# Kernel optimization log

Measured on AMD Instinct MI355X. Metric: run time of the kernel, lower is better.

Reference implementation:

```python
"""Hybrid streaming-encoder trunk: DEPTH layers of a macaron hybrid block.

Each layer (pre-RMSNorm, plain residual adds):
  x = x + 1/2 * SwiGLU_1(RMSNorm(x))
  h = RMSNorm(x); z = h @ w_in   (single combined projection, columns partitioned)
     head group A (16 channel blocks, width 1024): Griffin recurrent branch
        gelu(gate) * RG-LRU(causal depthwise conv4(x_branch))
     head group B (8 heads x 128, width 1024): chunked attention, chunk 64,
        each chunk attends to itself + previous 8 chunks (gathered 9-chunk band),
        learned per-head relative-position bias on clipped distance
     y = concat(RMSNorm_A(yA), RMSNorm_B(yB)) @ w_out ; x = x + y
  x = x + 1/2 * SwiGLU_2(RMSNorm(x))
Final RMSNorm.

Input x: (BATCH, SEQ, D_MODEL) float32. Output: (BATCH, SEQ, D_MODEL).
Per-layer parameters are stacked along a leading DEPTH axis.
"""
import jax, jax.numpy as jnp
from jax import lax
import numpy as np

D_MODEL = 2048
BATCH = 16
SEQ = 2048
DEPTH = 2

CHUNK = 64
LEFT_CHUNKS = 8
BAND_CHUNKS = LEFT_CHUNKS + 1
D_MIX = D_MODEL
D_LRU = D_MIX // 2
LRU_HEADS = 16
LRU_BLOCK = D_LRU // LRU_HEADS
CONV_WIDTH = 4
LRU_C = 8.0
D_ATT = D_MIX - D_LRU
ATT_HEADS = 8
HEAD_DIM = D_ATT // ATT_HEADS
MAX_REL = 128
N_REL = 2 * MAX_REL + 1
D_FF = 5632
D_IN = 2 * D_LRU + 3 * D_ATT
EPS = 1e-6
NEG_INF = -1e30


def rmsnorm(x, g):
    xf = x.astype(jnp.float32)
    y = xf * lax.rsqrt(jnp.mean(xf * xf, axis=-1, keepdims=True) + EPS)
    return (y * g.astype(jnp.float32)).astype(x.dtype)


def swiglu(h, w_gate, w_up, w_down):
    return (jax.nn.silu(h @ w_gate) * (h @ w_up)) @ w_down


def causal_dwconv(x, w, b):
    s = x.shape[1]
    xp = jnp.pad(x, ((0, 0), (CONV_WIDTH - 1, 0), (0, 0)))
    y = b
    for k in range(CONV_WIDTH):
        y = y + xp[:, k:k + s] * w[k]
    return y


def block_diag_linear(x, w, b):
    bsz, s, _ = x.shape
    xh = x.reshape(bsz, s, LRU_HEADS, LRU_BLOCK)
    return jnp.einsum('bshi,hij->bshj', xh, w).reshape(bsz, s, D_LRU) + b


def _lin_rec_combine(e1, e2):
    a1, b1 = e1
    a2, b2 = e2
    return a1 * a2, a2 * b1 + b2


def rg_lru(x, w_a, b_a, w_x, b_x, lam):
    r = jax.nn.sigmoid(block_diag_linear(x, w_a, b_a)).astype(jnp.float32)
    i = jax.nn.sigmoid(block_diag_linear(x, w_x, b_x)).astype(jnp.float32)
    log_a = -LRU_C * r * jax.nn.softplus(-lam.astype(jnp.float32))
    a = jnp.exp(log_a)
    mult = jnp.sqrt(-jnp.expm1(2.0 * log_a))
    u = mult * i * x.astype(jnp.float32)
    _, h = lax.associative_scan(_lin_rec_combine, (a, u), axis=1)
    return h.astype(x.dtype)


def chunk_attention(q, k, v, rel_table):
    bsz, s, _ = q.shape
    nc = s // CHUNK
    q = q.reshape(bsz, nc, CHUNK, ATT_HEADS, HEAD_DIM)
    k = k.reshape(bsz, nc, CHUNK, ATT_HEADS, HEAD_DIM)
    v = v.reshape(bsz, nc, CHUNK, ATT_HEADS, HEAD_DIM)
    pad = ((0, 0), (LEFT_CHUNKS, 0), (0, 0), (0, 0), (0, 0))
    kp = jnp.pad(k, pad)
    vp = jnp.pad(v, pad)
    band_idx = np.arange(nc)[:, None] + np.arange(BAND_CHUNKS)[None, :]
    nk = BAND_CHUNKS * CHUNK
    kb = kp[:, band_idx].reshape(bsz, nc, nk, ATT_HEADS, HEAD_DIM)
    vb = vp[:, band_idx].reshape(bsz, nc, nk, ATT_HEADS, HEAD_DIM)
    scores = jnp.einsum('bcqhd,bckhd->bhcqk', q, kb).astype(jnp.float32) * (HEAD_DIM ** -0.5)
    key_off = (np.arange(BAND_CHUNKS)[:, None] * CHUNK - LEFT_CHUNKS * CHUNK
               + np.arange(CHUNK)[None, :]).reshape(-1)
    rel = key_off[None, :] - np.arange(CHUNK)[:, None]
    rel_idx = np.clip(rel, -MAX_REL, MAX_REL) + MAX_REL
    bias = rel_table[:, rel_idx].astype(jnp.float32)
    valid = (np.arange(nc)[:, None] - LEFT_CHUNKS + np.arange(BAND_CHUNKS)[None, :]) >= 0
    valid = np.repeat(valid, CHUNK, axis=1)
    scores = scores + bias[None, :, None]
    scores = jnp.where(valid[None, None, :, None, :], scores, NEG_INF)
    p = jax.nn.softmax(scores, axis=-1).astype(v.dtype)
    o = jnp.einsum('bhcqk,bckhd->bcqhd', p, vb)
    return o.reshape(bsz, s, D_ATT)


def setup_inputs(seed: int = 0) -> dict:
    key = jax.random.key(seed)
    ks = jax.random.split(key, 24)
    f32 = jnp.float32

    def nrm(k, shape, fan_in):
        return jax.random.normal(k, shape, f32) * (fan_in ** -0.5)

    def gain(k, shape):
        return 1.0 + 0.02 * jax.random.normal(k, shape, f32)

    u = jax.random.uniform(ks[13], (DEPTH, D_LRU), f32, 0.9, 0.999)
    sig = u ** (1.0 / LRU_C)
    lam = jnp.log(sig) - jnp.log1p(-sig)
    return {
        "x": jax.random.normal(ks[0], (BATCH, SEQ, D_MODEL), f32),
        "ffn1_norm": gain(ks[1], (DEPTH, D_MODEL)),
        "ffn1_w_gate": nrm(ks[2], (DEPTH, D_MODEL, D_FF), D_MODEL),
        "ffn1_w_up": nrm(ks[3], (DEPTH, D_MODEL, D_FF), D_MODEL),
        "ffn1_w_down": nrm(ks[4], (DEPTH, D_FF, D_MODEL), D_FF),
        "mix_norm": gain(ks[5], (DEPTH, D_MODEL)),
        "w_in": nrm(ks[6], (DEPTH, D_MODEL, D_IN), D_MODEL),
        "conv_w": nrm(ks[7], (DEPTH, CONV_WIDTH, D_LRU), CONV_WIDTH),
        "conv_b": 0.01 * jax.random.normal(ks[8], (DEPTH, D_LRU), f32),
        "lru_gate_a_w": nrm(ks[9], (DEPTH, LRU_HEADS, LRU_BLOCK, LRU_BLOCK), LRU_BLOCK),
        "lru_gate_a_b": 0.01 * jax.random.normal(ks[10], (DEPTH, D_LRU), f32),
        "lru_gate_x_w": nrm(ks[11], (DEPTH, LRU_HEADS, LRU_BLOCK, LRU_BLOCK), LRU_BLOCK),
        "lru_gate_x_b": 0.01 * jax.random.normal(ks[12], (DEPTH, D_LRU), f32),
        "lru_lambda": lam,
        "rel_bias": 0.1 * jax.random.normal(ks[14], (DEPTH, ATT_HEADS, N_REL), f32),
        "lru_out_norm": gain(ks[15], (DEPTH, D_LRU)),
        "att_out_norm": gain(ks[16], (DEPTH, D_ATT)),
        "w_out": nrm(ks[17], (DEPTH, D_MIX, D_MODEL), D_MIX),
        "ffn2_norm": gain(ks[18], (DEPTH, D_MODEL)),
        "ffn2_w_gate": nrm(ks[19], (DEPTH, D_MODEL, D_FF), D_MODEL),
        "ffn2_w_up": nrm(ks[20], (DEPTH, D_MODEL, D_FF), D_MODEL),
        "ffn2_w_down": nrm(ks[21], (DEPTH, D_FF, D_MODEL), D_FF),
        "final_norm": gain(ks[22], (D_MODEL,)),
    }


def reference(x, ffn1_norm, ffn1_w_gate, ffn1_w_up, ffn1_w_down, mix_norm, w_in,
              conv_w, conv_b, lru_gate_a_w, lru_gate_a_b, lru_gate_x_w, lru_gate_x_b,
              lru_lambda, rel_bias, lru_out_norm, att_out_norm, w_out,
              ffn2_norm, ffn2_w_gate, ffn2_w_up, ffn2_w_down, final_norm):
    splits = [D_LRU, 2 * D_LRU, 2 * D_LRU + D_ATT, 2 * D_LRU + 2 * D_ATT]
    for l in range(DEPTH):
        h = rmsnorm(x, ffn1_norm[l])
        x = x + 0.5 * swiglu(h, ffn1_w_gate[l], ffn1_w_up[l], ffn1_w_down[l])
        h = rmsnorm(x, mix_norm[l])
        z = h @ w_in[l]
        xl, gl, q, k, v = jnp.split(z, splits, axis=-1)
        xl = causal_dwconv(xl, conv_w[l], conv_b[l])
        y_lru = rg_lru(xl, lru_gate_a_w[l], lru_gate_a_b[l], lru_gate_x_w[l],
                       lru_gate_x_b[l], lru_lambda[l]) * jax.nn.gelu(gl)
        y_att = chunk_attention(q, k, v, rel_bias[l])
        y = jnp.concatenate([rmsnorm(y_lru, lru_out_norm[l]),
                             rmsnorm(y_att, att_out_norm[l])], axis=-1)
        x = x + y @ w_out[l]
        h = rmsnorm(x, ffn2_norm[l])
        x = x + 0.5 * swiglu(h, ffn2_w_gate[l], ffn2_w_up[l], ffn2_w_down[l])
    return rmsnorm(x, final_norm)
```

## Files before the change

kernel.hip:

```cpp
#include <hip/hip_runtime.h>
#include <hip/hip_cooperative_groups.h>
#include <cstdio>
#include <cstdint>
namespace cg = cooperative_groups;

#define LAS __attribute__((address_space(3)))
#define LAUNDER(v) asm volatile("" : "+v"(v))
typedef unsigned short bf16_t;
typedef short bf16x8 __attribute__((ext_vector_type(8)));
typedef float f32x4 __attribute__((ext_vector_type(4)));
typedef float f32x2 __attribute__((ext_vector_type(2)));
typedef unsigned u32x4 __attribute__((ext_vector_type(4)));
typedef unsigned u32x2 __attribute__((ext_vector_type(2)));

constexpr int NB = 16, SEQ = 2048, M = NB * SEQ, D = 2048, FF = 5632, DIN = 5120, DL = 1024, NH = 8, HD = 128, NREL = 257, DEPTH = 2;
constexpr int ZLD = 3072;
constexpr float EPS = 1e-6f;
constexpr float LOG2E = 1.4426950408889634f;

constexpr size_t MiB = 1u << 20;
constexpr size_t SZ_WGU = (size_t)2 * FF * D * 2, SZ_WD = (size_t)D * FF * 2, SZ_WIN = (size_t)DIN * D * 2, SZ_WOUT = (size_t)D * D * 2;
constexpr size_t OFF_WGU1 = 0, OFF_WD1 = OFF_WGU1 + SZ_WGU, OFF_WIN = OFF_WD1 + SZ_WD, OFF_WOUT = OFF_WIN + SZ_WIN, OFF_WGU2 = OFF_WOUT + SZ_WOUT, OFF_WD2 = OFF_WGU2 + SZ_WGU;
constexpr size_t LAYER_W = OFF_WD2 + SZ_WD;
static_assert(LAYER_W == 160 * MiB, "weights per layer");
constexpr size_t WS_BIG = 2 * LAYER_W;
constexpr size_t WS_VT = WS_BIG + (size_t)M * ZLD * 2;
constexpr size_t WS_KH = WS_VT + (size_t)M * 1024 * 2;
constexpr size_t WS_H = WS_BIG + 352 * MiB;
constexpr size_t WS_H2 = WS_H + 128 * MiB;
constexpr size_t WS_SSQ = WS_H2 + 128 * MiB;
constexpr size_t WS_YP = WS_SSQ + 8 * MiB;
constexpr size_t WS_CTL = WS_YP + 4 * MiB;
constexpr size_t CTL_BYTES = 16384;
constexpr size_t WS_END = WS_CTL + 1 * MiB;
static_assert((size_t)M * FF * 2 == 352 * MiB, "hidden size");

constexpr int NWAVES = 8, NTHREADS = 512;
constexpr int LDS_BYTES = 147456;

__device__ __forceinline__ unsigned cvt_pk_bf16(float lo, float hi) { unsigned r; asm volatile("v_cvt_pk_bf16_f32 %0, %1, %2" : "=v"(r) : "v"(lo), "v"(hi)); return r; }
__device__ __forceinline__ float bf_lo(unsigned u) { return __uint_as_float(u << 16); }
__device__ __forceinline__ float bf_hi(unsigned u) { return __uint_as_float(u & 0xffff0000u); }
__device__ __forceinline__ float fast_exp2(float x) { return __builtin_amdgcn_exp2f(x); }
__device__ __forceinline__ float fast_rcp(float x) { return __builtin_amdgcn_rcpf(x); }
__device__ __forceinline__ float sigmoidf_(float x) { return fast_rcp(1.0f + fast_exp2(-LOG2E * x)); }

namespace pg8 {
constexpr int BM = 256, BK = 64, HALF = 128, HTB = HALF * BK * 2, STAGE_BYTES = 8 * HTB, NXCD = 8, WGM = 4;
__host__ __device__ __forceinline__ int lds_byte(int r, int c) { const int st = (r >> 4) * 2 + (c >> 5), rr = r & 15, cc = c & 31, ob = rr * 64 + cc * 2; return st * 1024 + (ob ^ (((ob >> 9) & 1) << 5)); }
__host__ __device__ __forceinline__ void stage_rc(int b, int& R, int& C) { const int st = b / 1024, sb = b % 1024, swz = sb ^ (((sb >> 9) & 1) << 5); R = (st >> 1) * 16 + swz / 64; C = (st & 1) * 32 + (swz % 64) / 2; }
__host__ __device__ __forceinline__ int perm32(int rho) { const int n = rho >> 4, i = rho & 15; return 8 * (i >> 2) + 4 * n + (i & 3); }

struct Unit { int pm, pn; };
struct Gemm { const bf16_t* A; const bf16_t* Bt; int M, N, K; };

struct StaticOrder {
    int nM, nN, nwg, G, c;
    __host__ __device__ void init(int M_, int N_, int G_, int c_) { nM = M_ / BM; nN = N_ / BM; nwg = nM * nN; G = G_; c = c_; }
    __host__ __device__ bool next(int i, Unit& u) const {
        const long L = (long)i * G + c; if (L >= nwg) return false;
        int wgid = (int)L; { const int q = nwg / NXCD, r = nwg % NXCD, xcd = wgid % NXCD, off = wgid / NXCD; wgid = (xcd < r ? xcd * (q + 1) : r * (q + 1) + (xcd - r) * q) + off; }
        const int nig = WGM * nN, gid = wgid / nig, fm = gid * WGM, gsz = (nM - fm) < WGM ? (nM - fm) : WGM;
        u.pm = fm + ((wgid % nig) % gsz); u.pn = (wgid % nig) / gsz; return true;
    }
    __device__ __forceinline__ void a_ready(const Unit&) const {}
    __device__ __forceinline__ void done(const Unit&) const {}
};


constexpr int LDS_RS = 131072 + 1024, LDS_RSPM = 131072 + 2048 + 64, LDS_SSP = 131072 + 4096;
__device__ __forceinline__ void rs_panel(LAS unsigned char* lds, const float* ssq, int pm) {
    volatile LAS int* pmL = (volatile LAS int*)(lds + LDS_RSPM); LAS float* rsL = (LAS float*)(lds + LDS_RS);
    if (pmL[0] != pm) {
        asm volatile("s_waitcnt lgkmcnt(0)" ::: "memory"); __builtin_amdgcn_s_barrier();
        const int t = threadIdx.x;
        if (t < 256) { const f32x4* pp = (const f32x4*)(ssq + (size_t)(pm * 256 + t) * 8); const f32x4 pa = pp[0], pb = pp[1];
            rsL[t] = __builtin_amdgcn_rsqf((((pa.x + pa.y) + (pa.z + pa.w)) + ((pb.x + pb.y) + (pb.z + pb.w))) * (1.0f / D) + EPS); }
        if (t == 0) pmL[0] = pm;
        asm volatile("s_waitcnt vmcnt(0) lgkmcnt(0)" ::: "memory"); __builtin_amdgcn_s_barrier();
    }
}
struct EpiSwiGLU {
    static constexpr bool PERM = true, AFTER_DRAIN = false, MIDK = false;
    bf16_t* O; int ldc; const float* ssq; LAS unsigned char* lds;
    __device__ __forceinline__ void operator()(const f32x4 (&acc)[2][2][4][2], const Unit& u, int wr, int wc, int fr, int fq) const {
        rs_panel(lds, ssq, u.pm);
        const LAS float* rsL = (const LAS float*)(lds + LDS_RS) + wr * 64 + fr;
        const int row0 = u.pm * BM + wr * 64 + fr; const int col0 = u.pn * HALF + wc * 32 + 8 * fq;
#pragma unroll
        for (int ai = 0; ai < 2; ++ai)
#pragma unroll
            for (int m = 0; m < 4; ++m) {
                bf16_t* rowp = O + (size_t)(row0 + ai * HALF + m * 16) * ldc + col0;
                const float rs = rsL[ai * HALF + m * 16];
                const float c1 = -LOG2E * rs, rs2 = rs * rs;
                float v[8];
#pragma unroll
                for (int n = 0; n < 2; ++n)
#pragma unroll
                    for (int hh = 0; hh < 2; ++hh) {
                        const f32x2 a2 = (f32x2){acc[ai][0][m][n][2 * hh], acc[ai][0][m][n][2 * hh + 1]}, b2 = (f32x2){acc[ai][1][m][n][2 * hh], acc[ai][1][m][n][2 * hh + 1]};
                        const f32x2 t2 = a2 * c1;
                        f32x2 d2; d2.x = fast_exp2(t2.x); d2.y = fast_exp2(t2.y); d2 = d2 + 1.0f;
                        f32x2 s2; s2.x = fast_rcp(d2.x); s2.y = fast_rcp(d2.y);
                        const f32x2 v2 = (a2 * b2) * (s2 * rs2);
                        v[n * 4 + 2 * hh] = v2.x; v[n * 4 + 2 * hh + 1] = v2.y; }
                u32x4 w; w.x = cvt_pk_bf16(v[0], v[1]); w.y = cvt_pk_bf16(v[2], v[3]); w.z = cvt_pk_bf16(v[4], v[5]); w.w = cvt_pk_bf16(v[6], v[7]);
                *(u32x4*)rowp = w;
            }
    }
};
template <bool HALFSC> struct EpiResid {
    static constexpr bool PERM = false, AFTER_DRAIN = false, MIDK = false;
    bf16_t* xb; float* ssq_part; LAS unsigned char* lds;
    __device__ __forceinline__ void operator()(const f32x4 (&acc)[2][2][4][2], const Unit& u, int wr, int wc, int fr, int fq) const {
        const float scale_ = HALFSC ? 0.5f : 1.0f; bf16_t* const xb_ = xb; float* const ssq_ = ssq_part;
        LAS float* pl = (LAS float*)(lds + LDS_SSP);
        const int col0 = u.pn * BM + wc * 32 + 4 * fq;
        const size_t base = (size_t)(u.pm * BM + wr * 64 + fr) * D + col0;
        u32x2 r[2][2][2][2];
#define ER_LOAD(buf, bb) do { _Pragma("unroll") for (int mm = 0; mm < 2; ++mm) _Pragma("unroll") for (int bj = 0; bj < 2; ++bj) _Pragma("unroll") for (int n = 0; n < 2; ++n) \
            r[buf][mm][bj][n] = *(const u32x2*)(xb_ + base + (size_t)(((bb) >> 1) * HALF + (((bb) & 1) * 2 + mm) * 16) * D + bj * HALF + n * 16); } while (0)
        ER_LOAD(0, 0);
#pragma unroll
        for (int bb = 0; bb < 4; ++bb) {
            if (bb < 3) ER_LOAD((bb + 1) & 1, bb + 1);
            const int ai = bb >> 1;
#pragma unroll
            for (int mm = 0; mm < 2; ++mm) { const int m = (bb & 1) * 2 + mm; const int rowl = ai * HALF + m * 16; const size_t off = base + (size_t)rowl * D; float ssum = 0.f;
#pragma unroll
                for (int bj = 0; bj < 2; ++bj)
#pragma unroll
                    for (int n = 0; n < 2; ++n) { const u32x2 rr = r[bb & 1][mm][bj][n]; const f32x4 a = acc[ai][bj][m][n];
                        const float o0 = bf_lo(rr.x) + a.x * scale_, o1 = bf_hi(rr.x) + a.y * scale_, o2 = bf_lo(rr.y) + a.z * scale_, o3 = bf_hi(rr.y) + a.w * scale_;
                        u32x2 w; w.x = cvt_pk_bf16(o0, o1); w.y = cvt_pk_bf16(o2, o3); *(u32x2*)(xb_ + off + bj * HALF + n * 16) = w;
                        ssum += (o0 * o0 + o1 * o1) + (o2 * o2 + o3 * o3); }
                ssum += __shfl_xor(ssum, 16); ssum += __shfl_xor(ssum, 32);
                if (fq == 0) pl[(rowl + wr * 64 + fr) * 4 + wc] = ssum;
            }
        }
#undef ER_LOAD
        asm volatile("s_waitcnt lgkmcnt(0)" ::: "memory"); __builtin_amdgcn_s_barrier();
        const int t = threadIdx.x;
        if (t < 256) { const f32x4 p = *(const LAS f32x4*)(pl + t * 4); ssq_[(size_t)(u.pm * BM + t) * 8 + u.pn] = (p.x + p.y) + (p.z + p.w); }
    }
};
constexpr int LDS_RS2 = 131072 + 8192, LDS_RS2PM = 131072 + 8192 + 2048 + 64;
__device__ __forceinline__ void rs2_panel(LAS unsigned char* lds, const float* yp, int pm) {
    volatile LAS int* pmL = (volatile LAS int*)(lds + LDS_RS2PM); LAS f32x2* rsL = (LAS f32x2*)(lds + LDS_RS2);
    if (pmL[0] != pm) {
        asm volatile("s_waitcnt lgkmcnt(0)" ::: "memory"); __builtin_amdgcn_s_barrier();
        const int t = threadIdx.x;
        if (t < 256) { const f32x4* pp = (const f32x4*)(yp + (size_t)(pm * 256 + t) * 24);
            const f32x4 a0 = pp[0], a1 = pp[1], a2 = pp[2], a3 = pp[3], b0 = pp[4], b1 = pp[5];
            const float sl = (((a0.x + a0.y) + (a0.z + a0.w)) + ((a1.x + a1.y) + (a1.z + a1.w))) + (((a2.x + a2.y) + (a2.z + a2.w)) + ((a3.x + a3.y) + (a3.z + a3.w)));
            const float sa = ((b0.x + b0.y) + (b0.z + b0.w)) + ((b1.x + b1.y) + (b1.z + b1.w));
            const float va = sa * (1.0f / 1024.f) + EPS, vl = sl * (1.0f / 1024.f) + EPS;
            rsL[t] = (f32x2){__builtin_amdgcn_rsqf(va), __builtin_amdgcn_rsqf(vl) * sqrtf(va)}; }
        if (t == 0) pmL[0] = pm;
        asm volatile("s_waitcnt vmcnt(0) lgkmcnt(0)" ::: "memory"); __builtin_amdgcn_s_barrier();
    }
}
struct EpiResidY {
    static constexpr bool PERM = false, AFTER_DRAIN = false, MIDK = true;
    bf16_t* xb; float* ssq_part; const float* yp; LAS unsigned char* lds;
    __device__ __forceinline__ void prep(const Unit& u) const { rs2_panel(lds, yp, u.pm); }
    __device__ __forceinline__ void mid(f32x4 (&acc)[2][2][4][2], const Unit& u, int wr, int wc, int fr, int fq) const {
        const LAS f32x2* rsL = (const LAS f32x2*)(lds + LDS_RS2) + wr * 64 + fr;
#pragma unroll
        for (int ai = 0; ai < 2; ++ai)
#pragma unroll
            for (int m = 0; m < 4; ++m) { const float q = rsL[ai * HALF + m * 16].y;
#pragma unroll
                for (int bj = 0; bj < 2; ++bj)
#pragma unroll
                    for (int n = 0; n < 2; ++n) acc[ai][bj][m][n] = acc[ai][bj][m][n] * q; }
    }
    __device__ __forceinline__ void operator()(const f32x4 (&acc)[2][2][4][2], const Unit& u, int wr, int wc, int fr, int fq) const {
        bf16_t* const xb_ = xb; float* const ssq_ = ssq_part;
        LAS float* pl = (LAS float*)(lds + LDS_SSP);
        const LAS f32x2* rsL = (const LAS f32x2*)(lds + LDS_RS2) + wr * 64 + fr;
        const int col0 = u.pn * BM + wc * 32 + 4 * fq;
        const size_t base = (size_t)(u.pm * BM + wr * 64 + fr) * D + col0;
        u32x2 r[2][2][2][2];
#define ER_LOAD(buf, bb) do { _Pragma("unroll") for (int mm = 0; mm < 2; ++mm) _Pragma("unroll") for (int bj = 0; bj < 2; ++bj) _Pragma("unroll") for (int n = 0; n < 2; ++n) \
            r[buf][mm][bj][n] = *(const u32x2*)(xb_ + base + (size_t)(((bb) >> 1) * HALF + (((bb) & 1) * 2 + mm) * 16) * D + bj * HALF + n * 16); } while (0)
        ER_LOAD(0, 0);
#pragma unroll
        for (int bb = 0; bb < 4; ++bb) {
            if (bb < 3) ER_LOAD((bb + 1) & 1, bb + 1);
            const int ai = bb >> 1;
#pragma unroll
            for (int mm = 0; mm < 2; ++mm) { const int m = (bb & 1) * 2 + mm; const int rowl = ai * HALF + m * 16; const size_t off = base + (size_t)rowl * D; float ssum = 0.f;
                const float scale_ = rsL[rowl].x;
#pragma unroll
                for (int bj = 0; bj < 2; ++bj)
#pragma unroll
                    for (int n = 0; n < 2; ++n) { const u32x2 rr = r[bb & 1][mm][bj][n]; const f32x4 a = acc[ai][bj][m][n];
                        const float o0 = bf_lo(rr.x) + a.x * scale_, o1 = bf_hi(rr.x) + a.y * scale_, o2 = bf_lo(rr.y) + a.z * scale_, o3 = bf_hi(rr.y) + a.w * scale_;
                        u32x2 w; w.x = cvt_pk_bf16(o0, o1); w.y = cvt_pk_bf16(o2, o3); *(u32x2*)(xb_ + off + bj * HALF + n * 16) = w;
                        ssum += (o0 * o0 + o1 * o1) + (o2 * o2 + o3 * o3); }
                ssum += __shfl_xor(ssum, 16); ssum += __shfl_xor(ssum, 32);
                if (fq == 0) pl[(rowl + wr * 64 + fr) * 4 + wc] = ssum;
            }
        }
#undef ER_LOAD
        asm volatile("s_waitcnt lgkmcnt(0)" ::: "memory"); __builtin_amdgcn_s_barrier();
        const int t = threadIdx.x;
        if (t < 256) { const f32x4 p = *(const LAS f32x4*)(pl + t * 4); ssq_[(size_t)(u.pm * BM + t) * 8 + u.pn] = (p.x + p.y) + (p.z + p.w); }
    }
};
struct EpiZ {
    static constexpr bool PERM = true, AFTER_DRAIN = false, MIDK = false;
    bf16_t* Z; bf16_t* Vt; bf16_t* Kh; const float* ssq; LAS unsigned char* lds;
    __device__ __forceinline__ void operator()(const f32x4 (&acc)[2][2][4][2], const Unit& u, int wr, int wc, int fr, int fq) const {
        rs_panel(lds, ssq, u.pm);
        float rs[2][4];
        { const LAS float* rsL = (const LAS float*)(lds + LDS_RS) + wr * 64 + fr;
#pragma unroll
          for (int ai = 0; ai < 2; ++ai)
#pragma unroll
            for (int m = 0; m < 4; ++m) rs[ai][m] = rsL[ai * HALF + m * 16]; }
        if (u.pn >= 12 && u.pn < 16) {
            const int b = (u.pm * BM) / SEQ; const int s0 = (u.pm * BM) % SEQ + wr * 64 + fr;
#pragma unroll
            for (int bj = 0; bj < 2; ++bj) {
                const int head = (u.pn - 12) * 2 + bj;
                bf16_t* hb = Kh + ((size_t)(b * NH + head) * SEQ + s0) * HD + wc * 32 + 8 * fq;
#pragma unroll
                for (int ai = 0; ai < 2; ++ai)
#pragma unroll
                    for (int m = 0; m < 4; ++m) { const f32x4 v0 = acc[ai][bj][m][0] * rs[ai][m], v1 = acc[ai][bj][m][1] * rs[ai][m];
                        u32x4 w; w.x = cvt_pk_bf16(v0[0], v0[1]); w.y = cvt_pk_bf16(v0[2], v0[3]); w.z = cvt_pk_bf16(v1[0], v1[1]); w.w = cvt_pk_bf16(v1[2], v1[3]);
                        *(u32x4*)(hb + (size_t)(ai * HALF + m * 16) * HD) = w; }
            }
        } else if (u.pn < 12) {
            const int row0 = u.pm * BM + wr * 64 + fr; const int col0 = u.pn * BM + wc * 32 + 8 * fq;
#pragma unroll
            for (int ai = 0; ai < 2; ++ai)
#pragma unroll
                for (int m = 0; m < 4; ++m) {
                    bf16_t* rowp = Z + (size_t)(row0 + ai * HALF + m * 16) * ZLD + col0;
#pragma unroll
                    for (int bj = 0; bj < 2; ++bj) { const f32x4 v0 = acc[ai][bj][m][0] * rs[ai][m], v1 = acc[ai][bj][m][1] * rs[ai][m];
                        u32x4 w; w.x = cvt_pk_bf16(v0[0], v0[1]); w.y = cvt_pk_bf16(v0[2], v0[3]); w.z = cvt_pk_bf16(v1[0], v1[1]); w.w = cvt_pk_bf16(v1[2], v1[3]);
                        *(u32x4*)(rowp + bj * HALF) = w; }
                }
        } else {
            const int b = (u.pm * BM) / SEQ; const int s0 = (u.pm * BM) % SEQ + wr * 64 + fr;
#pragma unroll
            for (int bj = 0; bj < 2; ++bj) {
                const int head = (u.pn - 16) * 2 + bj;
                bf16_t* hb = Vt + ((size_t)(b * NH + head) * HD + wc * 32 + 8 * fq) * SEQ + s0;
#pragma unroll
                for (int ai = 0; ai < 2; ++ai)
#pragma unroll
                    for (int m = 0; m < 4; ++m)
#pragma unroll
                        for (int n = 0; n < 2; ++n)
#pragma unroll
                            for (int i = 0; i < 4; ++i) {
                                const unsigned w = cvt_pk_bf16(acc[ai][bj][m][n][i] * rs[ai][m], 0.f);
                                hb[(size_t)(4 * n + i) * SEQ + ai * HALF + m * 16] = (bf16_t)(w & 0xffffu);
                            }
            }
        }
    }
};

template <class Epi, class Sched, bool ALIGN_EPI = false, bool SP2 = false>
__device__ __forceinline__ void gemm_phase(LAS unsigned char* lds, const Gemm g, const Sched& S, const Epi& E) {
    int tid_l = threadIdx.x; LAUNDER(tid_l);
    const int tid = tid_l, wid = __builtin_amdgcn_readfirstlane(tid >> 6), lane = tid & 63, wr = wid >> 2, wc = wid & 3, fr = lane & 15, fq = lane >> 4;
    const int K = g.K, nt = K / BK;
    unsigned voffA[2], voffB[2];
#pragma unroll
    for (int i = 0; i < 2; ++i) { int R, C; stage_rc(tid * 16 + i * 8192, R, C); const int Rb = Epi::PERM ? ((R & ~31) + perm32(R & 31)) : R;
        voffA[i] = (unsigned)(R * K + C) * 2u; voffB[i] = (unsigned)(Rb * K + C) * 2u; }
    const size_t kstep = (size_t)(BK * 2);
    const size_t hstep = (size_t)HALF * K * 2;
    const size_t tstep = 2 * hstep;
    const unsigned ldsw = (unsigned)wid * 1024u;
    const int aoff = lds_byte(wr * 64 + fr, fq * 8), boff = lds_byte(wc * 32 + fr, fq * 8);
#define PG8_SA(b, h) (((b) * 2 + (h)) * HTB)
#define PG8_SB(b, h) ((4 + (b) * 2 + (h)) * HTB)
#define PG8_STAGE(bufoff, gbase, voff) do { _Pragma("unroll") for (int _i = 0; _i < 2; ++_i) \
        __builtin_amdgcn_global_load_lds((const unsigned*)((const char*)(gbase) + (voff)[_i]), (LAS unsigned*)(lds + (bufoff) + ldsw + _i * 8192), 16, 0, 0); } while (0)
#define PG8_LDA(dst, b, h) do { _Pragma("unroll") for (int m = 0; m < 4; ++m) _Pragma("unroll") for (int k = 0; k < 2; ++k) dst[m][k] = *(const LAS bf16x8*)(lds + PG8_SA(b, h) + aoff + m * 2048 + k * 1024); } while (0)
#define PG8_LDB(dst, b, h) do { _Pragma("unroll") for (int n = 0; n < 2; ++n) _Pragma("unroll") for (int k = 0; k < 2; ++k) dst[n][k] = *(const LAS bf16x8*)(lds + PG8_SB(b, h) + boff + n * 2048 + k * 1024); } while (0)
#define PG8_MMA(ai, bj, At, Bt) do { __builtin_amdgcn_s_setprio(1); _Pragma("unroll") for (int m = 0; m < 4; ++m) _Pragma("unroll") for (int n = 0; n < 2; ++n) _Pragma("unroll") for (int k = 0; k < 2; ++k) \
        acc[ai][bj][m][n] = __builtin_amdgcn_mfma_f32_16x16x32_bf16(Bt[n][k], At[m][k], acc[ai][bj][m][n], 0, 0, 0); __builtin_amdgcn_s_setprio(0); } while (0)
#define PG8_MMA_NP(ai, bj, At, Bt) do { _Pragma("unroll") for (int m = 0; m < 4; ++m) _Pragma("unroll") for (int n = 0; n < 2; ++n) _Pragma("unroll") for (int k = 0; k < 2; ++k) \
        acc[ai][bj][m][n] = __builtin_amdgcn_mfma_f32_16x16x32_bf16(Bt[n][k], At[m][k], acc[ai][bj][m][n], 0, 0, 0); } while (0)
#define PG8_MMA2(ai, At, Ba, Bb) do { __builtin_amdgcn_s_setprio(1); PG8_MMA_NP(ai, 0, At, Ba); PG8_MMA_NP(ai, 1, At, Bb); __builtin_amdgcn_s_setprio(0); } while (0)
#define PG8_WAIT_V(n) asm volatile("s_waitcnt vmcnt(" #n ")" ::: "memory")
#define PG8_WAIT_L(n) asm volatile("s_waitcnt lgkmcnt(" #n ")" ::: "memory")
#define PG8_BAR __builtin_amdgcn_s_barrier()
// ... 375 lines not shown
            bm = fmaxf(bm, __shfl_xor(bm, 16)); bm = fmaxf(bm, __shfl_xor(bm, 32)); \
            const float mn = (bm > mrun[qt] + 8.0f) ? bm : mrun[qt];     \
            if (__builtin_amdgcn_ballot_w64(mn != mrun[qt]) != 0ull) { const float alpha = fast_exp2(mrun[qt] - mn); mrun[qt] = mn; lrun[qt] = lrun[qt] * alpha; \
                _Pragma("unroll") for (int dt = 0; dt < 8; ++dt) O[dt][qt] = O[dt][qt] * alpha; } \
            float ps = 0.f; \
            _Pragma("unroll") for (int e = 0; e < 8; ++e) { sv[e] = fast_exp2(sv[e] - mn); ps += sv[e]; } \
            lrun[qt] = lrun[qt] + ps; \
            u32x4 pk; pk.x = cvt_pk_bf16(sv[0], sv[1]); pk.y = cvt_pk_bf16(sv[2], sv[3]); pk.z = cvt_pk_bf16(sv[4], sv[5]); pk.w = cvt_pk_bf16(sv[6], sv[7]); \
            Pf[qt] = __builtin_bit_cast(bf16x8, pk); } \
        _Pragma("unroll") for (int dt = 0; dt < 8; ++dt) _Pragma("unroll") for (int qt = 0; qt < 2; ++qt) O[dt][qt] = __builtin_amdgcn_mfma_f32_16x16x32_bf16(Vf[dt], Pf[qt], O[dt][qt], 0, 0, 0); \
    } while (0)
__device__ __forceinline__ void attn_block(LAS unsigned char* lds, const bf16_t* zm, const bf16_t* Kh, const bf16_t* Vt, bf16_t* yraw, float* yp, const LAS float* biasAll, int b, int h, int g, int tid) {
    LAUNDER(tid);
    const int lane = tid & 63, wave = tid >> 6, fr = lane & 15, fq = lane >> 4;
    const int c = 4 * g + (wave >> 1), qh = wave & 1;
    const LAS float* bias = biasAll + h * NREL;
    const float bias0 = bias[0];
    const float SC = 0.08838834764831845f * LOG2E;
    bf16x8 Q[2][4];
#pragma unroll
    for (int qt = 0; qt < 2; ++qt) { const size_t tok = (size_t)b * SEQ + c * 64 + qh * 32 + qt * 16 + fr;
#pragma unroll
        for (int ks = 0; ks < 4; ++ks) Q[qt][ks] = *(const bf16x8*)(zm + tok * ZLD + 2048 + h * HD + ks * 32 + 8 * fq); }
    f32x4 O[8][2];
#pragma unroll
    for (int dt = 0; dt < 8; ++dt)
#pragma unroll
        for (int qt = 0; qt < 2; ++qt) O[dt][qt] = (f32x4){0.f, 0.f, 0.f, 0.f};
    float mrun[2] = {-1e30f, -1e30f}, lrun[2] = {0.f, 0.f};
    const int lo = g >= 2 ? 4 * g - 8 : 0, nch = 4 * g + 4 - lo;
    const int kr = tid >> 4, c16 = tid & 15;
    const int krho = ((kr >> 3) << 2) | (kr & 3);
    const int kst = ((((kr >> 2) & 1) * 4 + (c16 >> 2)) * 1024) + ((krho * 64 + (c16 & 3) * 16) ^ (krho >= 8 ? 32 : 0));
    const bf16_t* kg = Kh + ((size_t)(b * NH + h) * SEQ + kr) * HD + 8 * c16;
    const int vd = tid >> 2, vq = tid & 3;
    const int vst = 8192 + (vd >> 4) * 1024 + (((vd & 15) * 64 + vq * 16) ^ ((vd & 15) >= 8 ? 32 : 0));
    const bf16_t* vg = Vt + ((size_t)(b * NH + h) * HD + vd) * SEQ + 8 * vq;
    const int foff = (fr * 64 + fq * 16) ^ (fr >= 8 ? 32 : 0);
    LAS unsigned char* st = lds + LM_ATT;
    { const int k0 = lo * 64;
      const u32x4 kv0 = *(const u32x4*)(kg + (size_t)k0 * HD), kv1 = *(const u32x4*)(kg + (size_t)(k0 + 32) * HD); const u32x4 vv0 = *(const u32x4*)(vg + k0), vv1 = *(const u32x4*)(vg + k0 + 32);
      *(LAS u32x4*)(st + kst) = kv0; *(LAS u32x4*)(st + vst) = vv0; *(LAS u32x4*)(st + 16384 + kst) = kv1; *(LAS u32x4*)(st + 16384 + vst) = vv1; }
    __syncthreads();
#pragma unroll 1
    for (int ci = 0; ci < nch; ++ci) {
        const int kc = lo + ci;
        const int k0n = (lo + (ci + 1 < nch ? ci + 1 : ci)) * 64;
        const u32x4 kv0 = *(const u32x4*)(kg + (size_t)k0n * HD), kv1 = *(const u32x4*)(kg + (size_t)(k0n + 32) * HD); const u32x4 vv0 = *(const u32x4*)(vg + k0n), vv1 = *(const u32x4*)(vg + k0n + 32);
        if (kc >= c - 8 && kc <= c) {
            const bool farc = kc <= c - 3;
#pragma unroll 1
            for (int hf = 0; hf < 2; ++hf) {
                const LAS unsigned char* sb = st + (ci & 1) * 32768 + hf * 16384; const int k0 = kc * 64 + hf * 32;
                if (farc) ATT_COMPUTE(true); else ATT_COMPUTE(false);
            }
        }
        LAS unsigned char* nb = st + ((ci + 1) & 1) * 32768;
        *(LAS u32x4*)(nb + kst) = kv0; *(LAS u32x4*)(nb + vst) = vv0; *(LAS u32x4*)(nb + 16384 + kst) = kv1; *(LAS u32x4*)(nb + 16384 + vst) = vv1;
        __syncthreads();
    }
#pragma unroll
    for (int qt = 0; qt < 2; ++qt) {
        float l = lrun[qt]; l += __shfl_xor(l, 16); l += __shfl_xor(l, 32);
        const float inv = 1.0f / l;
        bf16_t* op = yraw + ((size_t)b * SEQ + c * 64 + qh * 32 + qt * 16 + fr) * D + 1024 + h * HD + 4 * fq;
        float q = 0.f;
#pragma unroll
        for (int dt = 0; dt < 8; ++dt) { const f32x4 o = O[dt][qt] * inv; u32x2 w; w.x = cvt_pk_bf16(o.x, o.y); w.y = cvt_pk_bf16(o.z, o.w); *(u32x2*)(op + dt * 16) = w; q += (o.x * o.x + o.y * o.y) + (o.z * o.z + o.w * o.w); }
        q += __shfl_xor(q, 16); q += __shfl_xor(q, 32);
        if (fq == 0) yp[((size_t)b * SEQ + c * 64 + qh * 32 + qt * 16 + fr) * 24 + 16 + h] = q;
    }
}
#undef ATT_COMPUTE

#define XB_TMO      128
#define XB_XCNT(j)  (256  + 64 * (j))
#define XB_XSUB(j)  (1280 + 64 * (j))
#define XB_XGEN(j)  (2304 + 64 * (j))
#define XB_TOP      3328
#define XB_TOPGEN   3392
#define XCD_BAR_WORDS 3456
#define XB_SPIN_CAP (1u << 18)
__device__ __forceinline__ unsigned xb_ld(unsigned* p)              { return __hip_atomic_load(p, __ATOMIC_RELAXED, __HIP_MEMORY_SCOPE_AGENT); }
__device__ __forceinline__ unsigned xb_add(unsigned* p, unsigned v) { return __hip_atomic_fetch_add(p, v, __ATOMIC_RELAXED, __HIP_MEMORY_SCOPE_AGENT); }
__device__ __forceinline__ unsigned xb_xcc_id() { return (unsigned)__builtin_amdgcn_s_getreg((3 << 11) | 20) & 0xFu; }
#define XB_SPIN(cond, bar) do { unsigned _sp = 0; while (cond) { __builtin_amdgcn_s_sleep(1); \
    if ((++_sp & 255u) == 0u) { if (xb_ld(&(bar)[XB_TMO])) break; if (_sp > XB_SPIN_CAP) { atomicAdd(&(bar)[XB_TMO], 1u); break; } } } } while (0)
struct XcdBarrier { unsigned* bar; unsigned x; volatile LAS unsigned* st; };
__device__ __forceinline__ XcdBarrier xcd_barrier_post(unsigned* bar, volatile LAS unsigned* st) {
    XcdBarrier b; b.bar = bar; b.x = xb_xcc_id(); b.st = st;
    if (threadIdx.x == 0) (void)xb_add(&bar[XB_XCNT(b.x)], 1u);
    return b;
}
__device__ __forceinline__ void xcd_barrier_complete(unsigned* bar, unsigned x, unsigned& nloc, unsigned& nx) {
    const unsigned G = gridDim.x * gridDim.y * gridDim.z;
    unsigned sum, cnt, mine, sp = 0u;
    for (;;) {
        sum = 0u; cnt = 0u; mine = 0u;
#pragma unroll
        for (unsigned j = 0; j < 16; ++j) { const unsigned c = xb_ld(&bar[XB_XCNT(j)]); sum += c; cnt += (c > 0u) ? 1u : 0u; mine = (j == x) ? c : mine; }
        if (sum == G) break;
        __builtin_amdgcn_s_sleep(1);
        if ((++sp & 255u) == 0u) { if (xb_ld(&bar[XB_TMO])) break; if (sp > XB_SPIN_CAP) { atomicAdd(&bar[XB_TMO], 1u); break; } }
    }
    nloc = mine > 0u ? mine : 1u; nx = cnt > 0u ? cnt : 1u;
}
__device__ __forceinline__ void xcd_barrier(const XcdBarrier& b) {
    asm volatile("s_waitcnt vmcnt(0)" ::: "memory");
    __syncthreads();
    if (threadIdx.x == 0) {
        unsigned* bar = b.bar;
        __builtin_amdgcn_s_waitcnt(0);
        unsigned nloc = b.st[0], nx = b.st[1];
        if (nloc == 0u) { xcd_barrier_complete(bar, b.x, nloc, nx); b.st[0] = nloc; b.st[1] = nx; }
        const unsigned old = xb_add(&bar[XB_XSUB(b.x)], 1u);
        const unsigned gen = old / nloc;
        if (old + 1u == (gen + 1u) * nloc) {
            __builtin_amdgcn_fence(__ATOMIC_RELEASE, "agent");
            asm volatile("s_waitcnt vmcnt(0)" ::: "memory");
            const unsigned og = xb_add(&bar[XB_TOP], 1u);
            const unsigned tg = og / nx;
            if (og + 1u == (tg + 1u) * nx) xb_add(&bar[XB_TOPGEN], 1u);
            else XB_SPIN(xb_ld(&bar[XB_TOPGEN]) == tg, bar);
            __builtin_amdgcn_fence(__ATOMIC_ACQUIRE, "agent");
            xb_add(&bar[XB_XGEN(b.x)], 1u);
            asm volatile("s_waitcnt vmcnt(0)" ::: "memory");
        } else {
            XB_SPIN(xb_ld(&bar[XB_XGEN(b.x)]) == gen, bar);
            __builtin_amdgcn_fence(__ATOMIC_ACQUIRE, "agent");
            asm volatile("s_waitcnt vmcnt(0)" ::: "memory");
        }
    }
    __syncthreads();
}

struct Args { const float* in[23]; float* out; unsigned char* ws; int pad0, pad1; };

__global__ void __launch_bounds__(NTHREADS, 2) mk_fwd(Args args) {
    extern __shared__ __attribute__((aligned(16))) unsigned char lds_raw[];
    LAS unsigned char* lds = (LAS unsigned char*)lds_raw;
    cg::grid_group grid = cg::this_grid();
    const int tid = threadIdx.x, lane = tid & 63, wave = __builtin_amdgcn_readfirstlane(tid >> 6);
    const int G = gridDim.x, bx = blockIdx.x;
    const int gw = bx * NWAVES + wave, NGW = G * NWAVES;
    typedef const float* cfp;
    const __attribute__((address_space(4))) cfp* inp = (const __attribute__((address_space(4))) cfp*)__builtin_amdgcn_kernarg_segment_ptr();
#define INP(k) (inp[k])
#define LAUNDER_S(v) asm volatile("" : "+s"(v))
    unsigned char* ws = args.ws;
    float* out = args.out;
    volatile LAS unsigned* bst = (volatile LAS unsigned*)(lds + 131072 + 64);
    if (tid < 2) bst[tid] = 0u;
    __syncthreads();
    if (bx == 0) for (int i = tid; i < XCD_BAR_WORDS; i += NTHREADS) ((unsigned*)(ws + WS_CTL))[i] = 0u;
#define GRID_BAR() do { XcdBarrier xb_; xb_.bar = (unsigned*)(args.ws + WS_CTL); xb_.x = xb_xcc_id(); xb_.st = (volatile LAS unsigned*)(lds + 131072 + 64); xcd_barrier(xb_); } while (0)
    bf16_t* HID = (bf16_t*)(ws + WS_BIG); bf16_t* ZM = (bf16_t*)(ws + WS_BIG); bf16_t* VT = (bf16_t*)(ws + WS_VT); bf16_t* KH = (bf16_t*)(ws + WS_KH); bf16_t* HB = (bf16_t*)(ws + WS_H); bf16_t* HB2 = (bf16_t*)(ws + WS_H2); float* SSQ = (float*)(ws + WS_SSQ); float* YP = (float*)(ws + WS_YP);

    {
        LAS float* scr = (LAS float*)(lds + wave * 16384);
        constexpr int I_G = (D / 64) * (FF / 32), I_D = (FF / 64) * (D / 32), I_IN = (D / 64) * (DIN / 32), I_O = (D / 64) * (D / 32);
        constexpr int PER_LAYER = 4 * I_G + 2 * I_D + I_IN + I_O;
        for (int it = gw; it < DEPTH * PER_LAYER; it += NGW) {
            const int l = it / PER_LAYER; int r = it % PER_LAYER;
            unsigned char* wl = ws + (size_t)l * LAYER_W;
            if (r < I_G) { p0_transpose_item(INP(2) + (size_t)l * D * FF, INP(1) + (size_t)l * D, D, FF, (bf16_t*)(wl + OFF_WGU1), 0, scr, r, lane); continue; } r -= I_G;
            if (r < I_G) { p0_transpose_item(INP(3) + (size_t)l * D * FF, INP(1) + (size_t)l * D, D, FF, (bf16_t*)(wl + OFF_WGU1), 128, scr, r, lane); continue; } r -= I_G;
            if (r < I_D) { p0_transpose_item(INP(4) + (size_t)l * FF * D, nullptr, FF, D, (bf16_t*)(wl + OFF_WD1), -1, scr, r, lane); continue; } r -= I_D;
            if (r < I_IN) { p0_transpose_item(INP(6) + (size_t)l * D * DIN, INP(5) + (size_t)l * D, D, DIN, (bf16_t*)(wl + OFF_WIN), -1, scr, r, lane); continue; } r -= I_IN;
            if (r < I_O) { p0_transpose_item(INP(17) + (size_t)l * D * D, INP(15) + (size_t)l * DL, D, D, (bf16_t*)(wl + OFF_WOUT), -1, scr, r, lane, INP(16) + (size_t)l * DL); continue; } r -= I_O;
            if (r < I_G) { p0_transpose_item(INP(19) + (size_t)l * D * FF, INP(18) + (size_t)l * D, D, FF, (bf16_t*)(wl + OFF_WGU2), 0, scr, r, lane); continue; } r -= I_G;
            if (r < I_G) { p0_transpose_item(INP(20) + (size_t)l * D * FF, INP(18) + (size_t)l * D, D, FF, (bf16_t*)(wl + OFF_WGU2), 128, scr, r, lane); continue; } r -= I_G;
            p0_transpose_item(INP(21) + (size_t)l * FF * D, nullptr, FF, D, (bf16_t*)(wl + OFF_WD2), -1, scr, r, lane);
        }
        cast_rows_bf16(INP(0), HB, SSQ, gw, NGW, lane);
    }
    grid.sync();
    (void)xcd_barrier_post((unsigned*)(ws + WS_CTL), bst);

#pragma unroll 1
    for (int l = 0; l < DEPTH; ++l) {
        unsigned char* wl = ws + (size_t)l * LAYER_W;
#pragma unroll 1
        for (int f = 0; f < 2; ++f) {
            LAUNDER_S(inp);
            {
                pg8::Gemm g{HB, (const bf16_t*)(wl + (f ? OFF_WGU2 : OFF_WGU1)), M, 2 * FF, D}; pg8::StaticOrder S; S.init(M, 2 * FF, G, bx);
                { if (tid == 0) *(volatile LAS int*)(lds + pg8::LDS_RSPM) = -1; __syncthreads(); }
                pg8::EpiSwiGLU E{HID, FF, SSQ + (size_t)(3 * l + (f ? 2 : 0)) * M * 8, lds};
                pg8::gemm_phase<pg8::EpiSwiGLU, pg8::StaticOrder, true, true>(lds, g, S, E);
            }
            GRID_BAR();
            {
                pg8::Gemm g{HID, (const bf16_t*)(wl + (f ? OFF_WD2 : OFF_WD1)), M, D, FF}; pg8::StaticOrder S; S.init(M, D, G, bx);
                pg8::EpiResid<true> E{HB, SSQ + (size_t)(3 * l + (f ? 3 : 1)) * M * 8, lds};
                pg8::gemm_phase<pg8::EpiResid<true>, pg8::StaticOrder, true, true>(lds, g, S, E);
            }
            GRID_BAR();
            if (f == 0) {
                {
                    pg8::Gemm g{HB, (const bf16_t*)(wl + OFF_WIN), M, DIN, D}; pg8::StaticOrder S; S.init(M, DIN, G, bx);
                    { if (tid == 0) *(volatile LAS int*)(lds + pg8::LDS_RSPM) = -1; __syncthreads(); }
                    pg8::EpiZ E{ZM, VT, KH, SSQ + (size_t)(3 * l + 1) * M * 8, lds};
                    pg8::gemm_phase<pg8::EpiZ, pg8::StaticOrder, true, true>(lds, g, S, E);
                }
                GRID_BAR();
                {
                    LAS float* biasL = (LAS float*)(lds + LM_BIAS);
                    const float* rb = INP(14) + (size_t)l * NH * NREL;
                    int tid_m = tid; LAUNDER(tid_m);
                    for (int i = tid_m; i < NH * NREL; i += NTHREADS) biasL[i] = rb[i] * LOG2E;
                    __syncthreads();
                    for (int u = bx; u < NB * 16; u += G)
                        lru_unit(lds, ZM, HB2, YP, INP(7) + (size_t)l * 4 * DL, INP(8) + (size_t)l * DL, INP(9) + (size_t)l * 16 * 64 * 64, INP(10) + (size_t)l * DL,
                                 INP(11) + (size_t)l * 16 * 64 * 64, INP(12) + (size_t)l * DL, INP(13) + (size_t)l * DL, u >> 4, u & 15, tid);
                    for (int bu = bx; bu < 1024; bu += G) {
                        const int kk = bu >> 8, bxv = bu & 255;
                        const int ag = ((bxv & 7) + 2 * kk) & 7, ap = (bxv >> 3) + 32 * kk;
                        attn_block(lds, ZM, KH, VT, HB2, YP, biasL, ap >> 3, ap & 7, ag, tid);
                    }
                }
                GRID_BAR();
                {
                    pg8::Gemm g{HB2, (const bf16_t*)(wl + OFF_WOUT), M, D, D}; pg8::StaticOrder S; S.init(M, D, G, bx);
                    { if (tid == 0) *(volatile LAS int*)(lds + pg8::LDS_RS2PM) = -1; __syncthreads(); }
                    pg8::EpiResidY E{HB, SSQ + (size_t)(3 * l + 2) * M * 8, YP, lds};
                    { pg8::Unit u0; if (S.next(0, u0)) E.prep(u0); }
                    pg8::gemm_phase<pg8::EpiResidY, pg8::StaticOrder, true, true>(lds, g, S, E);
                }
                GRID_BAR();
            } else {
                if (l + 1 == DEPTH) rms_rows_bf16_to_f32(HB, INP(22), out, gw, NGW, lane);
            }
        }
    }
}

extern "C" void kernel_launch(void* const* d_in, const int* in_sizes, int n_in, void* d_out, int out_size, void* d_ws, size_t ws_size, hipStream_t stream) {
    static int grid = 0;
    if (grid == 0) {
        if (n_in != 23 || in_sizes[0] != M * D || out_size != M * D || ws_size < WS_END) {
            fprintf(stderr, "kernel_launch: unexpected shapes: n_in %d in0 %d out %d ws %zu (need %zu)\n", n_in, n_in > 0 ? in_sizes[0] : -1, out_size, ws_size, (size_t)WS_END); grid = -1; return; }
        int dev = 0, cus = 0, per_cu = 0;
        hipGetDevice(&dev); hipDeviceGetAttribute(&cus, hipDeviceAttributeMultiprocessorCount, dev);
        if (hipFuncSetAttribute((const void*)mk_fwd, hipFuncAttributeMaxDynamicSharedMemorySize, LDS_BYTES) != hipSuccess) fprintf(stderr, "kernel_launch: hipFuncSetAttribute failed\n");
        if (hipOccupancyMaxActiveBlocksPerMultiprocessor(&per_cu, (const void*)mk_fwd, NTHREADS, LDS_BYTES) != hipSuccess || per_cu < 1) { fprintf(stderr, "kernel_launch: occupancy query gave %d\n", per_cu); per_cu = 1; }
        (void)hipGetLastError();
        grid = cus * per_cu;
        if (grid > 256) grid = 256;
    }
    if (grid < 0) return;
    Args a{};
    for (int i = 0; i < 23; ++i) a.in[i] = (const float*)d_in[i];
    a.out = (float*)d_out; a.ws = (unsigned char*)d_ws;
    void* kargs[] = {&a};
    hipError_t e = hipLaunchCooperativeKernel((const void*)mk_fwd, dim3(grid), dim3(NTHREADS), kargs, LDS_BYTES, stream);
    if (e != hipSuccess) fprintf(stderr, "kernel_launch: cooperative launch failed: %s (grid %d)\n", hipGetErrorString(e), grid);
}
```

Before: 9.942 ms.

## Fuse final RMSNorm into last down-projection GEMM epilogue with row-panel counters

The last layer's FFN2 down-projection epilogue now adds the residual, publishes per-tile partial sums of squares, and spins on a per-row-panel atomic counter until all column tiles of that panel have reported. It then applies the final RMSNorm and writes fp32 output directly. This removes the final grid barrier and the separate normalization pass that re-read the bf16 hidden state. The cost is intra-GEMM spin-waiting that depends on all tiles of a panel being co-resident or scheduled in order, which risks stalls or a deadlock that the spin-limit fallback would turn into wrong results.

```diff
diff --git a/kernel.hip b/kernel.hip
--- a/kernel.hip
+++ b/kernel.hip
@@ -143,6 +143,67 @@
         asm volatile("s_waitcnt lgkmcnt(0)" ::: "memory"); __builtin_amdgcn_s_barrier();
         const int t = threadIdx.x;
         if (t < 256) { const f32x4 p = *(const LAS f32x4*)(pl + t * 4); ssq_[(size_t)(u.pm * BM + t) * 8 + u.pn] = (p.x + p.y) + (p.z + p.w); }
+    }
+};
+struct EpiResidFinal {
+    static constexpr bool PERM = false, AFTER_DRAIN = false, MIDK = false;
+    const bf16_t* xb; float* out; const float* gfin; float* part; unsigned* cnt; LAS unsigned char* lds;
+    __device__ __forceinline__ void operator()(f32x4 (&acc)[2][2][4][2], const Unit& u, int wr, int wc, int fr, int fq) const {
+        const bf16_t* const xb_ = xb; float* const out_ = out; const float* const g_ = gfin; float* const part_ = part; unsigned* const cnt_ = cnt + 64 * u.pm;
+        LAS float* pl = (LAS float*)(lds + LDS_SSP); LAS float* rsL = (LAS float*)(lds + LDS_RS);
+        const int col0 = u.pn * BM + wc * 32 + 4 * fq;
+        const size_t base = (size_t)(u.pm * BM + wr * 64 + fr) * D + col0;
+        u32x2 r[2][2][2][2];
+#define ER_LOAD(buf, bb) do { _Pragma("unroll") for (int mm = 0; mm < 2; ++mm) _Pragma("unroll") for (int bj = 0; bj < 2; ++bj) _Pragma("unroll") for (int n = 0; n < 2; ++n) \
+            r[buf][mm][bj][n] = *(const u32x2*)(xb_ + base + (size_t)(((bb) >> 1) * HALF + (((bb) & 1) * 2 + mm) * 16) * D + bj * HALF + n * 16); } while (0)
+        ER_LOAD(0, 0);
+#pragma unroll
+        for (int bb = 0; bb < 4; ++bb) {
+            if (bb < 3) ER_LOAD((bb + 1) & 1, bb + 1);
+            const int ai = bb >> 1;
+#pragma unroll
+            for (int mm = 0; mm < 2; ++mm) { const int m = (bb & 1) * 2 + mm; const int rowl = ai * HALF + m * 16; float ssum = 0.f;
+#pragma unroll
+                for (int bj = 0; bj < 2; ++bj)
+#pragma unroll
+                    for (int n = 0; n < 2; ++n) { const u32x2 rr = r[bb & 1][mm][bj][n]; const f32x4 a = acc[ai][bj][m][n];
+                        const float o0 = bf_lo(rr.x) + a.x * 0.5f, o1 = bf_hi(rr.x) + a.y * 0.5f, o2 = bf_lo(rr.y) + a.z * 0.5f, o3 = bf_hi(rr.y) + a.w * 0.5f;
+                        acc[ai][bj][m][n] = (f32x4){o0, o1, o2, o3};
+                        ssum += (o0 * o0 + o1 * o1) + (o2 * o2 + o3 * o3); }
+                ssum += __shfl_xor(ssum, 16); ssum += __shfl_xor(ssum, 32);
+                if (fq == 0) pl[(rowl + wr * 64 + fr) * 4 + wc] = ssum;
+            }
+        }
+#undef ER_LOAD
+        asm volatile("s_waitcnt lgkmcnt(0)" ::: "memory"); __builtin_amdgcn_s_barrier(); asm volatile("" ::: "memory");
+        const int t = threadIdx.x;
+        if (t < 256) { const f32x4 p = *(const LAS f32x4*)(pl + t * 4); __hip_atomic_store(part_ + (size_t)(u.pm * BM + t) * 8 + u.pn, (p.x + p.y) + (p.z + p.w), __ATOMIC_RELAXED, __HIP_MEMORY_SCOPE_AGENT); }
+        asm volatile("s_waitcnt vmcnt(0)" ::: "memory");
+        if (t < 256 && (t & 63) == 0) (void)__hip_atomic_fetch_add(cnt_, 1u, __ATOMIC_RELAXED, __HIP_MEMORY_SCOPE_AGENT);
+        if (t < 64) {
+            unsigned spins = 0u;
+            while ((unsigned)__builtin_amdgcn_readfirstlane((int)__hip_atomic_load(cnt_, __ATOMIC_RELAXED, __HIP_MEMORY_SCOPE_AGENT)) < 32u) { __builtin_amdgcn_s_sleep(2); if (++spins > (1u << 20)) break; }
+            __builtin_amdgcn_fence(__ATOMIC_ACQUIRE, "agent");
+        }
+        asm volatile("s_waitcnt vmcnt(0) lgkmcnt(0)" ::: "memory"); __builtin_amdgcn_s_barrier(); asm volatile("" ::: "memory");
+        if (t < 256) { const float* pp = part_ + (size_t)(u.pm * BM + t) * 8; float sq = 0.f;
+#pragma unroll
+            for (int j = 0; j < 8; ++j) sq += __hip_atomic_load(pp + j, __ATOMIC_RELAXED, __HIP_MEMORY_SCOPE_AGENT);
+            rsL[t] = __builtin_amdgcn_rsqf(sq * (1.0f / D) + EPS); }
+        asm volatile("s_waitcnt vmcnt(0) lgkmcnt(0)" ::: "memory"); __builtin_amdgcn_s_barrier(); asm volatile("" ::: "memory");
+        f32x4 g4[2][2];
+#pragma unroll
+        for (int bj = 0; bj < 2; ++bj)
+#pragma unroll
+            for (int n = 0; n < 2; ++n) g4[bj][n] = *(const f32x4*)(g_ + col0 + bj * HALF + n * 16);
+#pragma unroll
+        for (int ai = 0; ai < 2; ++ai)
+#pragma unroll
+            for (int m = 0; m < 4; ++m) { const int rowl = ai * HALF + m * 16; const float rs = rsL[rowl + wr * 64 + fr]; const size_t off = base + (size_t)rowl * D;
+#pragma unroll
+                for (int bj = 0; bj < 2; ++bj)
+#pragma unroll
+                    for (int n = 0; n < 2; ++n) *(f32x4*)(out_ + off + bj * HALF + n * 16) = acc[ai][bj][m][n] * rs * g4[bj][n]; }
     }
 };
 constexpr int LDS_RS2 = 131072 + 8192, LDS_RS2PM = 131072 + 8192 + 2048 + 64;
@@ -824,7 +885,7 @@
     volatile LAS unsigned* bst = (volatile LAS unsigned*)(lds + 131072 + 64);
     if (tid < 2) bst[tid] = 0u;
     __syncthreads();
-    if (bx == 0) for (int i = tid; i < XCD_BAR_WORDS; i += NTHREADS) ((unsigned*)(ws + WS_CTL))[i] = 0u;
+    if (bx == 0) for (int i = tid; i < 12288; i += NTHREADS) ((unsigned*)(ws + WS_CTL))[i] = 0u;
 #define GRID_BAR() do { XcdBarrier xb_; xb_.bar = (unsigned*)(args.ws + WS_CTL); xb_.x = xb_xcc_id(); xb_.st = (volatile LAS unsigned*)(lds + 131072 + 64); xcd_barrier(xb_); } while (0)
     bf16_t* HID = (bf16_t*)(ws + WS_BIG); bf16_t* ZM = (bf16_t*)(ws + WS_BIG); bf16_t* VT = (bf16_t*)(ws + WS_VT); bf16_t* KH = (bf16_t*)(ws + WS_KH); bf16_t* HB = (bf16_t*)(ws + WS_H); bf16_t* HB2 = (bf16_t*)(ws + WS_H2); float* SSQ = (float*)(ws + WS_SSQ); float* YP = (float*)(ws + WS_YP);
 
@@ -864,10 +925,15 @@
             GRID_BAR();
             {
                 pg8::Gemm g{HID, (const bf16_t*)(wl + (f ? OFF_WD2 : OFF_WD1)), M, D, FF}; pg8::StaticOrder S; S.init(M, D, G, bx);
-                pg8::EpiResid<true> E{HB, SSQ + (size_t)(3 * l + (f ? 3 : 1)) * M * 8, lds};
-                pg8::gemm_phase<pg8::EpiResid<true>, pg8::StaticOrder, true, true>(lds, g, S, E);
-            }
-            GRID_BAR();
+                if (l + 1 == DEPTH && f == 1) {
+                    pg8::EpiResidFinal E{HB, out, INP(22), SSQ + (size_t)6 * M * 8, (unsigned*)(ws + WS_CTL) + 4096, lds};
+                    pg8::gemm_phase<pg8::EpiResidFinal, pg8::StaticOrder, true, true>(lds, g, S, E);
+                } else {
+                    pg8::EpiResid<true> E{HB, SSQ + (size_t)(3 * l + (f ? 3 : 1)) * M * 8, lds};
+                    pg8::gemm_phase<pg8::EpiResid<true>, pg8::StaticOrder, true, true>(lds, g, S, E);
+                }
+            }
+            if (!(l + 1 == DEPTH && f == 1)) GRID_BAR();
             if (f == 0) {
                 {
                     pg8::Gemm g{HB, (const bf16_t*)(wl + OFF_WIN), M, DIN, D}; pg8::StaticOrder S; S.init(M, DIN, G, bx);
@@ -901,7 +967,6 @@
                 }
                 GRID_BAR();
             } else {
-                if (l + 1 == DEPTH) rms_rows_bf16_to_f32(HB, INP(22), out, gw, NGW, lane);
             }
         }
     }
```

Result: no change. 9.923 ms (-0.2%).
